# Optimization experiments

Hardware: AMD Instinct MI355X
Metric: run time of the kernel (lower is better)

Reference implementation:

```python
"""Hybrid decoder layer (Hymba-style parallel head groups) with macaron SwiGLU FFNs.

Input  x: (BATCH, SEQ, D_MODEL) float32.
16 learned meta tokens are prepended, giving a length L = SEQ + 16 stream.
Per layer:
  x += 1/2 * SwiGLU(RMSNorm(x))                      (macaron half-step FFN #1)
  h  = RMSNorm(x); p = h @ w_in                       (single combined projection, 2560 columns)
     columns [0:512)    -> diff-attention queries (4 heads x 2 maps x 64)
     columns [512:1024) -> diff-attention keys    (4 heads x 2 maps x 64)
     columns [1024:1536)-> diff-attention values  (4 heads x 128)
     columns [1536:2560)-> Conformer conv GLU input (2 x 512 channels)
  a  = causal differential attention with rotary (theta 1e4, full 64-dim heads)
  c  = GLU -> causal depthwise conv (width 31) -> channel LayerNorm -> swish
  x += concat([a, c]) @ w_out                         (single output projection)
  x += 1/2 * SwiGLU(RMSNorm(x))                      (macaron half-step FFN #2)
Final RMSNorm; meta positions are dropped.
Output: (BATCH, SEQ, D_MODEL).
"""
import math
import jax, jax.numpy as jnp
from jax import lax

D_MODEL = 1024
BATCH = 4
SEQ = 8192
DEPTH = 1

N_META = 16
D_ATTN = D_MODEL // 2
D_CONV = D_MODEL // 2
D_MIX = D_ATTN + D_CONV
HEAD_DIM = 64
N_DIFF_HEADS = D_ATTN // (2 * HEAD_DIM)
CONV_WIDTH = 31
D_FF = 2816
ROPE_THETA = 10000.0
Q_BLOCK = 128
NORM_EPS = 1e-5
D_IN_PROJ = 3 * D_ATTN + 2 * D_CONV


def rmsnorm(x, g):
    xf = x.astype(jnp.float32)
    y = xf * lax.rsqrt(jnp.mean(xf * xf, axis=-1, keepdims=True) + NORM_EPS)
    return (y * g.astype(jnp.float32)).astype(x.dtype)


def swiglu_ffn(x, w_gate, w_up, w_down):
    return (jax.nn.silu(x @ w_gate) * (x @ w_up)) @ w_down


def rope_tables(length):
    pos = jnp.arange(length, dtype=jnp.float32)
    inv_freq = ROPE_THETA ** (-jnp.arange(0, HEAD_DIM, 2, dtype=jnp.float32) / HEAD_DIM)
    ang = pos[:, None] * inv_freq[None, :]
    return jnp.cos(ang), jnp.sin(ang)


def apply_rope(x, cos, sin):
    half = HEAD_DIM // 2
    x1, x2 = x[..., :half], x[..., half:]
    return jnp.concatenate([x1 * cos - x2 * sin, x2 * cos + x1 * sin], axis=-1)


def diff_attention(q, k, v, lam, subln_w, lambda_init):
    """Causal differential attention.
    q, k: (B, L, 2*H*HEAD_DIM) -> 2H sub-heads (head h uses sub-heads 2h, 2h+1)
    v:    (B, L, H*2*HEAD_DIM)
    returns (B, L, D_ATTN)
    """
    B, L, _ = q.shape
    H = N_DIFF_HEADS
    n_blk = -(-L // Q_BLOCK)
    Lp = n_blk * Q_BLOCK
    pad = ((0, 0), (0, Lp - L), (0, 0))
    q = jnp.pad(q, pad).reshape(B, Lp, 2 * H, HEAD_DIM).transpose(0, 2, 1, 3).astype(jnp.float32)
    k = jnp.pad(k, pad).reshape(B, Lp, 2 * H, HEAD_DIM).transpose(0, 2, 1, 3).astype(jnp.float32)
    v = jnp.pad(v, pad).reshape(B, Lp, H, 2 * HEAD_DIM).transpose(0, 2, 1, 3).astype(jnp.float32)
    cos, sin = rope_tables(Lp)
    q = apply_rope(q, cos, sin) * (HEAD_DIM ** -0.5)
    k = apply_rope(k, cos, sin)
    kpos = jnp.arange(Lp)

    def block(i):
        start = i * Q_BLOCK
        qb = lax.dynamic_slice_in_dim(q, start, Q_BLOCK, axis=2)
        s = jnp.einsum('bhqd,bhkd->bhqk', qb, k)
        qpos = start + jnp.arange(Q_BLOCK)
        s = jnp.where(kpos[None, :] <= qpos[:, None], s, -jnp.inf)
        p = jax.nn.softmax(s, axis=-1).reshape(B, H, 2, Q_BLOCK, Lp)
        p = p[:, :, 0] - lam * p[:, :, 1]
        return jnp.einsum('bhqk,bhkv->bhqv', p, v)

    o = lax.map(block, jnp.arange(n_blk))
    o = o.transpose(1, 0, 3, 2, 4).reshape(B, Lp, H, 2 * HEAD_DIM)[:, :L]
    o = rmsnorm(o, subln_w) * (1.0 - lambda_init)
    return o.reshape(B, L, D_ATTN)


def conformer_conv(u, conv_w, conv_b, ln_g, ln_b):
    """u: (B, L, 2*D_CONV) pointwise-projected input -> (B, L, D_CONV)."""
    a, g = jnp.split(u, 2, axis=-1)
    z = a * jax.nn.sigmoid(g)
    z = lax.conv_general_dilated(
        z, conv_w[:, None, :].astype(z.dtype), window_strides=(1,),
        padding=[(CONV_WIDTH - 1, 0)],
        dimension_numbers=('NWC', 'WIO', 'NWC'),
        feature_group_count=D_CONV) + conv_b
    zf = z.astype(jnp.float32)
    mu = jnp.mean(zf, axis=-1, keepdims=True)
    var = jnp.mean(jnp.square(zf - mu), axis=-1, keepdims=True)
    zf = (zf - mu) * lax.rsqrt(var + NORM_EPS) * ln_g.astype(jnp.float32) + ln_b.astype(jnp.float32)
    return jax.nn.silu(zf).astype(u.dtype)


def setup_inputs(seed: int = 0) -> dict:
    key = jax.random.key(seed)
    ks = jax.random.split(key, 24)
    f32 = jnp.float32

    def nrm(k, shape, scale):
        return jax.random.normal(k, shape, f32) * scale

    def gain(k, shape):
        return 1.0 + 0.02 * jax.random.normal(k, shape, f32)

    return {
        "x": jax.random.normal(ks[0], (BATCH, SEQ, D_MODEL), f32),
        "meta_tokens": nrm(ks[1], (N_META, D_MODEL), 1.0),
        "ffn1_norm": gain(ks[2], (DEPTH, D_MODEL)),
        "ffn1_w_gate": nrm(ks[3], (DEPTH, D_MODEL, D_FF), D_MODEL ** -0.5),
        "ffn1_w_up": nrm(ks[4], (DEPTH, D_MODEL, D_FF), D_MODEL ** -0.5),
        "ffn1_w_down": nrm(ks[5], (DEPTH, D_FF, D_MODEL), D_FF ** -0.5),
        "mix_norm": gain(ks[6], (DEPTH, D_MODEL)),
        "w_in": nrm(ks[7], (DEPTH, D_MODEL, D_IN_PROJ), D_MODEL ** -0.5),
        "lambda_q1": nrm(ks[8], (DEPTH, HEAD_DIM), 0.1),
        "lambda_k1": nrm(ks[9], (DEPTH, HEAD_DIM), 0.1),
        "lambda_q2": nrm(ks[10], (DEPTH, HEAD_DIM), 0.1),
        "lambda_k2": nrm(ks[11], (DEPTH, HEAD_DIM), 0.1),
        "subln_w": gain(ks[12], (DEPTH, 2 * HEAD_DIM)),
        "conv_w": nrm(ks[13], (DEPTH, CONV_WIDTH, D_CONV), CONV_WIDTH ** -0.5),
        "conv_b": nrm(ks[14], (DEPTH, D_CONV), 0.02),
        "conv_ln_g": gain(ks[15], (DEPTH, D_CONV)),
        "conv_ln_b": nrm(ks[16], (DEPTH, D_CONV), 0.02),
        "w_out": nrm(ks[17], (DEPTH, D_MIX, D_MODEL), D_MIX ** -0.5),
        "ffn2_norm": gain(ks[18], (DEPTH, D_MODEL)),
        "ffn2_w_gate": nrm(ks[19], (DEPTH, D_MODEL, D_FF), D_MODEL ** -0.5),
        "ffn2_w_up": nrm(ks[20], (DEPTH, D_MODEL, D_FF), D_MODEL ** -0.5),
        "ffn2_w_down": nrm(ks[21], (DEPTH, D_FF, D_MODEL), D_FF ** -0.5),
        "final_norm": gain(ks[22], (D_MODEL,)),
    }


def reference(x, meta_tokens, ffn1_norm, ffn1_w_gate, ffn1_w_up, ffn1_w_down,
              mix_norm, w_in, lambda_q1, lambda_k1, lambda_q2, lambda_k2, subln_w,
              conv_w, conv_b, conv_ln_g, conv_ln_b, w_out,
              ffn2_norm, ffn2_w_gate, ffn2_w_up, ffn2_w_down, final_norm):
    B = x.shape[0]
    meta = jnp.broadcast_to(meta_tokens.astype(x.dtype)[None], (B, N_META, D_MODEL))
    h_res = jnp.concatenate([meta, x], axis=1)

    for l in range(DEPTH):
        h = rmsnorm(h_res, ffn1_norm[l])
        h_res = h_res + 0.5 * swiglu_ffn(h, ffn1_w_gate[l], ffn1_w_up[l], ffn1_w_down[l])

        h = rmsnorm(h_res, mix_norm[l])
        proj = h @ w_in[l]
        q, k, v, u = jnp.split(proj, [D_ATTN, 2 * D_ATTN, 3 * D_ATTN], axis=-1)
        lambda_init = 0.8 - 0.6 * math.exp(-0.3 * l)
        lam = (jnp.exp(jnp.sum(lambda_q1[l].astype(jnp.float32) * lambda_k1[l].astype(jnp.float32)))
               - jnp.exp(jnp.sum(lambda_q2[l].astype(jnp.float32) * lambda_k2[l].astype(jnp.float32)))
               + lambda_init)
        a = diff_attention(q, k, v, lam, subln_w[l], lambda_init).astype(h_res.dtype)
        c = conformer_conv(u, conv_w[l], conv_b[l], conv_ln_g[l], conv_ln_b[l])
        h_res = h_res + jnp.concatenate([a, c], axis=-1) @ w_out[l]

        h = rmsnorm(h_res, ffn2_norm[l])
        h_res = h_res + 0.5 * swiglu_ffn(h, ffn2_w_gate[l], ffn2_w_up[l], ffn2_w_down[l])

    y = rmsnorm(h_res, final_norm)
    return y[:, N_META:]
```

## Files before the change

kernel.hip:

```cpp
#include <hip/hip_runtime.h>
#include <stdint.h>
#include <math.h>
#include <cstdio>
#include <cstdint>

typedef unsigned short bf16_t;
__device__ __forceinline__ float bf2f(bf16_t v) { return __uint_as_float(((unsigned)v) << 16); }
__device__ __forceinline__ bf16_t f2bf(float f) { unsigned u = __float_as_uint(f); return (bf16_t)((u + 0x7fffu + ((u >> 16) & 1u)) >> 16); }

constexpr int NB = 4, S = 8192, D = 1024, NMETA = 16, LSEQ = S + NMETA;
constexpr int M = NB * S;
constexpr int MP = M + 256;
constexpr int RALL = M + NMETA;
constexpr int DFF = 2816, DIN = 2560, DA = 512, DC = 512, HD = 64, NH = 4, CW = 31;
constexpr float EPS = 1e-5f;
constexpr float C2 = 0.125f * 1.4426950408889634f;
constexpr float LAMBDA_INIT = 0.2f;

constexpr size_t MiB = 1u << 20;
constexpr size_t WS_CTL = 0;
constexpr size_t WS_ROPE = 1 * MiB;
constexpr size_t WS_SS = 4 * MiB;
constexpr size_t WS_W = 6 * MiB;
constexpr size_t WS_XR = 48 * MiB;
// ... 757 lines not shown
  for(;t+5<NT;t+=2){
    STEP(pB0,pB1,pA0,pA1,t,true,true,true);     WAIT_BAR(2); RESC(); ROT();
    STEP(pA0,pA1,pB0,pB1,t+1,true,true,true);   WAIT_BAR(2); RESC(); ROT();
  }
  #undef CMASK
  #define CMASK(P0,P1,t) do{int jb_=(t)-(NT-4); if(jb_>=0)cmask(P0,P1,jb_,qrel,hi);}while(0)
  #define ENDW(tt) do{ if((tt)+3<NT){WAIT_BAR(2);} else if((tt)+2<NT){WAIT_BAR(1);} else {WAIT_BAR(0);} }while(0)
  for(;t+1<NT;t+=2){
    STEP(pB0,pB1,pA0,pA1,t,(t+3<NT),(t+1<NT),(t+1<NT));       ENDW(t);   RESC(); ROT();
    STEP(pA0,pA1,pB0,pB1,t+1,(t+4<NT),(t+2<NT),(t+2<NT));     ENDW(t+1); RESC(); ROT();
  }
  { float sacc=pA0[0]+pA0[1]; _Pragma("unroll") for(int r=2;r<16;++r)sacc+=pA0[r]; _Pragma("unroll") for(int r=0;r<16;++r)sacc+=pA1[r]; l_reg+=sacc;
    pw0=(u32x4){PKW(pA0,0),PKW(pA0,2),PKW(pA0,4),PKW(pA0,6)};pw1=(u32x4){PKW(pA0,8),PKW(pA0,10),PKW(pA0,12),PKW(pA0,14)};pw2=(u32x4){PKW(pA1,0),PKW(pA1,2),PKW(pA1,4),PKW(pA1,6)};pw3=(u32x4){PKW(pA1,8),PKW(pA1,10),PKW(pA1,12),PKW(pA1,14)};
    SBAR(); pv(o,vb0+sl_prev,PAF(0),PAF(1),PAF(2),PAF(3)); }
  #undef PKW
  #undef PAF
  #undef VFR
  #undef PIN
  #undef MX3
  #undef GAPA
  #undef GAPB
  #undef EX
  #undef VRD
  #undef KRD
  #undef STEP
  #undef ENDW
  int eh=hi,er=r32,el=lane; asm volatile("":"+v"(eh),"+v"(er),"+v"(el));
  {auto rr=__builtin_amdgcn_permlane32_swap(__float_as_uint(l_reg),__float_as_uint(l_reg),false,false);l_reg=__uint_as_float(rr[0])+__uint_as_float(rr[1]);}
  if(eh==0)wsf[32+er]=l_reg;asm volatile("s_waitcnt lgkmcnt(0)":::"memory");
  float* sc=A.SC+(size_t)A.vh*(QB*64)+(size_t)(wid*QBLK)*64;
  if(A.mode==0){
    #pragma unroll
    for(int r=0;r<16;++r){const int orow=crow(r,eh); const float rl=__builtin_amdgcn_rcpf(wsf[32+orow]);
      #pragma unroll
      for(int d0=0;d0<2;++d0)sc[orow*64+d0*32+er]=o[d0][r]*rl;}
  } else {
    const float lam=A.lam;
    float q[16];
    #pragma unroll
    for(int r=0;r<16;++r){const int orow=crow(r,eh); const float rl=__builtin_amdgcn_rcpf(wsf[32+orow]); float qq=0.f;
      #pragma unroll
      for(int d0=0;d0<2;++d0){ const float d=sc[orow*64+d0*32+er]-lam*(o[d0][r]*rl); o[d0][r]=d; qq+=d*d; }
      q[r]=half_sum(qq);}
    if(A.mode==1){
      #pragma unroll
      for(int r=0;r<16;++r){const int orow=crow(r,eh);
        #pragma unroll
        for(int d0=0;d0<2;++d0)sc[orow*64+d0*32+er]=o[d0][r];
        if(er==0)wsf[64+orow]=q[r];}
    } else {
      asm volatile("s_waitcnt lgkmcnt(0)":::"memory");
      float rn[16];
      #pragma unroll
      for(int r=0;r<16;++r)rn[r]=rsqrtf((q[r]+wsf[64+crow(r,eh)])*(1.f/128.f)+1e-5f)*0.8f;
      const float* sc0=A.SC+(size_t)(wid*QBLK)*64;
      bf16*stg=(bf16*)(shm+LDS_OST)+wid*2048;
      bf16*Ow=A.Ow+(long)(wid*QBLK)*OPITCH;
      #pragma unroll
      for(int half=0;half<2;++half){
        const float w0=A.subw[half*64+er],w1=A.subw[half*64+32+er];
        #pragma unroll
        for(int r=0;r<16;++r){const int orow=crow(r,eh);
          const float v0=half==0?sc0[orow*64+er]:o[0][r], v1=half==0?sc0[orow*64+32+er]:o[1][r];
          stg[orow*64+er]=__float2bfloat16(v0*rn[r]*w0); stg[orow*64+32+er]=__float2bfloat16(v1*rn[r]*w1);}
        asm volatile("s_waitcnt lgkmcnt(0)":::"memory");
        #pragma unroll
        for(int i=0;i<4;++i){const int row=i*8+(el>>3),ch=el&7; const u32x4 v=*(const u32x4*)(stg+row*64+ch*8); *(u32x4*)(Ow+(long)row*OPITCH+half*64+ch*8)=v;}
        asm volatile("s_waitcnt lgkmcnt(0)":::"memory");
      }
    }
  }
  asm volatile("s_waitcnt vmcnt(0) lgkmcnt(0)\n\ts_barrier":::"memory");
  #undef DMA_K
  #undef DMA_V
  #undef DMA_K0
  #undef DMA_V0
  #undef CMASK
  #undef START
  #undef RESC
  #undef ROT
}
constexpr int ATTN_LDS_BYTES=LDS_BYTES;
#undef SBAR
#undef WAIT_BAR
}

constexpr int NWAVES = 8;
constexpr int N_PHASES = 9;

constexpr size_t WS_WGU1 = WS_W, WS_WD1 = WS_WGU1 + 11 * MiB, WS_WIN = WS_WD1 + 6 * MiB, WS_WO = WS_WIN + 5 * MiB, WS_WGU2 = WS_WO + 2 * MiB, WS_WD2 = WS_WGU2 + 11 * MiB;
static_assert(WS_WD2 + 6 * MiB <= WS_XR, "weight copies fit below XR");
constexpr size_t WS_SC = 440 * MiB;
static_assert(WS_END <= WS_SC && WS_SC + 256 * (size_t)131072 <= 512 * MiB, "scratch map");
constexpr size_t CTL_ZERO_BYTES = 256 * 1024;
constexpr int CW_TMO = 0, CW_CODE = 1, CW_LAM = 1024, CW_BAR = 4096;

constexpr int RING_OFF = 0, RING_BYTES = 131072;
constexpr int CONVRED_OFF = RING_BYTES;
constexpr int LDSCTL_OFF = RING_BYTES + 512, MISC_OFF = LDSCTL_OFF + 320;
constexpr int LDS_BYTES = 147456;
static_assert(MISC_OFF + 128 <= LDS_BYTES, "LDS map");

#define GAS __attribute__((address_space(1)))
#define LAS __attribute__((address_space(3)))
typedef unsigned short bf16;
typedef unsigned v4u __attribute__((ext_vector_type(4)));
typedef float f32x4 __attribute__((ext_vector_type(4)));
typedef GAS unsigned gu32;
#define RLX_AGENT __ATOMIC_RELAXED, __HIP_MEMORY_SCOPE_AGENT
#define LDS_WAIT() asm volatile("s_waitcnt lgkmcnt(0)" ::: "memory")
#define VM_WAIT() asm volatile("s_waitcnt vmcnt(0)" ::: "memory")
__device__ __forceinline__ unsigned pk2(float lo, float hi) { return (unsigned)f2bf(lo) | ((unsigned)f2bf(hi) << 16); }

#define XB_TMO      128
#define XB_XCNT(j)  (256  + 64 * (j))
#define XB_XSUB(j)  (1280 + 64 * (j))
#define XB_XGEN(j)  (2304 + 64 * (j))
#define XB_TOP      3328
#define XB_TOPGEN   3392
#define XCD_BAR_WORDS 3456
#define XB_SPIN_CAP (1u << 18)

__device__ __forceinline__ unsigned xb_ld(unsigned* p)              { return __hip_atomic_load(p, __ATOMIC_RELAXED, __HIP_MEMORY_SCOPE_AGENT); }
__device__ __forceinline__ unsigned xb_add(unsigned* p, unsigned v) { return __hip_atomic_fetch_add(p, v, __ATOMIC_RELAXED, __HIP_MEMORY_SCOPE_AGENT); }
__device__ __forceinline__ unsigned xb_xcc_id() { return (unsigned)__builtin_amdgcn_s_getreg((3 << 11) | 20) & 0xFu; }
#define XB_SPIN(cond, bar) do { unsigned _sp = 0; while (cond) { __builtin_amdgcn_s_sleep(1); \
    if ((++_sp & 255u) == 0u) { if (xb_ld(&(bar)[XB_TMO])) break; if (_sp > XB_SPIN_CAP) { atomicAdd(&(bar)[XB_TMO], 1u); break; } } } } while (0)

struct XcdBarrier {
    unsigned* bar; unsigned x;
    volatile LAS unsigned* st;
};

__device__ __forceinline__ XcdBarrier xcd_barrier_post(unsigned* bar, volatile LAS unsigned* st) {
    XcdBarrier b; b.bar = bar; b.x = xb_xcc_id(); b.st = st;
    if (threadIdx.x == 0) (void)xb_add(&bar[XB_XCNT(b.x)], 1u);
    return b;
}
__device__ __forceinline__ void xcd_barrier_complete(unsigned* bar, unsigned x, unsigned& nloc, unsigned& nx) {
    const unsigned G = gridDim.x * gridDim.y * gridDim.z;
    unsigned sum, cnt, mine, sp = 0u;
    for (;;) {
        sum = 0u; cnt = 0u; mine = 0u;
#pragma unroll
        for (unsigned j = 0; j < 16; ++j) { const unsigned c = xb_ld(&bar[XB_XCNT(j)]); sum += c; cnt += (c > 0u) ? 1u : 0u; mine = (j == x) ? c : mine; }
        if (sum == G) break;
        __builtin_amdgcn_s_sleep(1);
        if ((++sp & 255u) == 0u) { if (xb_ld(&bar[XB_TMO])) break; if (sp > XB_SPIN_CAP) { atomicAdd(&bar[XB_TMO], 1u); break; } }
    }
    nloc = mine > 0u ? mine : 1u; nx = cnt > 0u ? cnt : 1u;
}

__device__ __forceinline__ void xcd_barrier(const XcdBarrier& b) {
    asm volatile("s_waitcnt vmcnt(0)" ::: "memory");
    __syncthreads();
    if (threadIdx.x == 0) {
        unsigned* bar = b.bar;
        __builtin_amdgcn_s_waitcnt(0);
        unsigned nloc = b.st[0], nx = b.st[1];
        if (nloc == 0u) { xcd_barrier_complete(bar, b.x, nloc, nx); b.st[0] = nloc; b.st[1] = nx; }
        const unsigned old = xb_add(&bar[XB_XSUB(b.x)], 1u);
        const unsigned gen = old / nloc;
        if (old + 1u == (gen + 1u) * nloc) {
            __builtin_amdgcn_fence(__ATOMIC_RELEASE, "agent");
            asm volatile("s_waitcnt vmcnt(0)" ::: "memory");
            const unsigned og = xb_add(&bar[XB_TOP], 1u);
            const unsigned tg = og / nx;
            if (og + 1u == (tg + 1u) * nx) xb_add(&bar[XB_TOPGEN], 1u);
            else XB_SPIN(xb_ld(&bar[XB_TOPGEN]) == tg, bar);
            __builtin_amdgcn_fence(__ATOMIC_ACQUIRE, "agent");
            xb_add(&bar[XB_XGEN(b.x)], 1u);
            asm volatile("s_waitcnt vmcnt(0)" ::: "memory");
        } else {
            XB_SPIN(xb_ld(&bar[XB_XGEN(b.x)]) == gen, bar);
            __builtin_amdgcn_fence(__ATOMIC_ACQUIRE, "agent");
            asm volatile("s_waitcnt vmcnt(0)" ::: "memory");
        }
    }
    __syncthreads();
}


__device__ __forceinline__ void p0_transpose_item(const float* W, int K, int N, const float* gain, bf16* WT, int dst_row0, LAS float* scr, int kb, int nb, int lane) {
    const int k0 = 64 * kb, n0 = 32 * nb;
#pragma unroll 8
    for (int i = 0; i < 32; ++i) { const int kk = 2 * i + (lane >> 5); const float g = gain ? gain[k0 + kk] : 1.0f; scr[kk * 33 + (lane & 31)] = W[(size_t)(k0 + kk) * N + n0 + (lane & 31)] * g; }
    LDS_WAIT(); asm volatile("" ::: "memory");
    const int c = lane & 7;
#pragma unroll
    for (int j = 0; j < 4; ++j) { const int n = (lane >> 3) + 8 * j; const LAS float* s = scr + (8 * c) * 33 + n;
        v4u o; o.x = pk2(s[0 * 33], s[1 * 33]); o.y = pk2(s[2 * 33], s[3 * 33]); o.z = pk2(s[4 * 33], s[5 * 33]); o.w = pk2(s[6 * 33], s[7 * 33]);
        *(GAS v4u*)(WT + (size_t)(dst_row0 + n) * K + k0 + 8 * c) = o; }
    LDS_WAIT(); asm volatile("" ::: "memory");
}
__device__ __forceinline__ int map_gu(int n, int up) { return 256 * (n >> 7) + 128 * up + (n & 127); }
__device__ __forceinline__ int map_in(int c) {
    if (c < 1024) { const int base = c & 512, cc = c & 511, s = cc >> 6, half = (cc >> 5) & 1, d = cc & 31; return base + 256 * (s >> 2) + 128 * half + 32 * (s & 3) + d; }
    if (c < 1536) return c;
    const int j = (c - 1536) & 511, g = (c - 1536) >> 9; return 1536 + 256 * (j >> 7) + 128 * g + (j & 127);
}

struct Ptrs {
    const float *x, *meta, *f1n, *f1g, *f1u, *f1d, *mixn, *win, *lq1, *lk1, *lq2, *lk2, *subw, *cw, *cb, *clg, *clb, *wout, *f2n, *f2g, *f2u, *f2d, *fng;
    float* out; unsigned char* ws;
};

__device__ __forceinline__ void p0_prologue(const Ptrs& P, LAS unsigned char* lds, int vcu, int G, int wave, int lane, int tid) {
    unsigned char* ws = P.ws;
    LAS float* scr = (LAS float*)(lds + RING_OFF + wave * 16384);
    const int gw = vcu * NWAVES + wave, NGW = G * NWAVES;
    constexpr int I_GU = (D / 64) * (DFF / 32), I_DN = (DFF / 64) * (D / 32), I_IN = (D / 64) * (DIN / 32), I_O = (D / 64) * (D / 32);
    constexpr int NITEMS = 4 * I_GU + 2 * I_DN + I_IN + I_O;
    for (int it = gw; it < NITEMS; it += NGW) {
        int r = it;
        if (r < 2 * I_GU) { const int up = r >= I_GU; r -= up * I_GU; const int nb = r % (DFF / 32), kb = r / (DFF / 32);
            p0_transpose_item(up ? P.f1u : P.f1g, D, DFF, P.f1n, (bf16*)(ws + WS_WGU1), map_gu(32 * nb, up), scr, kb, nb, lane); continue; } r -= 2 * I_GU;
        if (r < 2 * I_GU) { const int up = r >= I_GU; r -= up * I_GU; const int nb = r % (DFF / 32), kb = r / (DFF / 32);
            p0_transpose_item(up ? P.f2u : P.f2g, D, DFF, P.f2n, (bf16*)(ws + WS_WGU2), map_gu(32 * nb, up), scr, kb, nb, lane); continue; } r -= 2 * I_GU;
        if (r < I_DN) { const int nb = r % (D / 32), kb = r / (D / 32); p0_transpose_item(P.f1d, DFF, D, nullptr, (bf16*)(ws + WS_WD1), 32 * nb, scr, kb, nb, lane); continue; } r -= I_DN;
        if (r < I_DN) { const int nb = r % (D / 32), kb = r / (D / 32); p0_transpose_item(P.f2d, DFF, D, nullptr, (bf16*)(ws + WS_WD2), 32 * nb, scr, kb, nb, lane); continue; } r -= I_DN;
        if (r < I_IN) { const int nb = r % (DIN / 32), kb = r / (DIN / 32); p0_transpose_item(P.win, D, DIN, P.mixn, (bf16*)(ws + WS_WIN), map_in(32 * nb), scr, kb, nb, lane); continue; } r -= I_IN;
        { const int nb = r % (D / 32), kb = r / (D / 32); p0_transpose_item(P.wout, D, D, nullptr, (bf16*)(ws + WS_WO), 32 * nb, scr, kb, nb, lane); }
    }
    bf16* XB = (bf16*)(ws + WS_XB); float* XR = (float*)(ws + WS_XR); float* ss = (float*)(ws + WS_SS);
    for (int m = gw; m < RALL; m += NGW) {
        const float* src = m < M ? P.x + (size_t)m * D : P.meta + (size_t)(m - M) * D;
        const GAS f32x4* xr = (const GAS f32x4*)src + lane;
        f32x4 v[4]; float s = 0.f;
#pragma unroll
        for (int j = 0; j < 4; ++j) { v[j] = xr[64 * j]; s += (v[j].x * v[j].x + v[j].y * v[j].y) + (v[j].z * v[j].z + v[j].w * v[j].w); }
        s = wave_sum(s);
        GAS unsigned long long* o8 = (GAS unsigned long long*)(XB + (size_t)m * D) + lane;
#pragma unroll
        for (int j = 0; j < 4; ++j) o8[64 * j] = (unsigned long long)pk2(v[j].x, v[j].y) | ((unsigned long long)pk2(v[j].z, v[j].w) << 32);
        if (m >= M) {
#pragma unroll
            for (int j = 0; j < 4; ++j) ((GAS f32x4*)(XR + (size_t)m * D) + lane)[64 * j] = v[j];
        }
        if (lane == 0) ss[m] = s;
    }
    const int gt = vcu * NWAVES * 64 + tid, NGT = G * NWAVES * 64;
    for (int i = gt; i < 3 * MP; i += NGT) ss[MP + i] = 0.f;
    float2* rope = (float2*)(ws + WS_ROPE);
    for (int idx = gt; idx < LSEQ * 32; idx += NGT) {
        const int pos = idx >> 5, i = idx & 31;
        const double inv = exp2(-(double)i * (13.287712379549449 / 32.0));
        double sn, cs; nv::sincos_d((double)pos * inv, sn, cs);
        rope[idx] = make_float2((float)cs, (float)sn);
    }
    if (gt == 0) {
        float a = 0.f, b = 0.f;
        for (int i = 0; i < HD; ++i) { a += P.lq1[i] * P.lk1[i]; b += P.lq2[i] * P.lk2[i]; }
        ((float*)(ws + WS_CTL))[CW_LAM] = expf(a) - expf(b) + LAMBDA_INIT;
    }
}

template <int P, int PEND> struct ConvIn {
    static __device__ __forceinline__ void run(float (&y)[64], const float (&w)[CW], const bf16* Zc, int b, int t0) {
        const int tt = t0 - (CW - 1) + P;
        const int row = tt >= 0 ? b * S + tt : (tt >= -NMETA ? M + NMETA + tt : -1);
        const float z = row >= 0 ? bf2f(Zc[(size_t)row * 512]) : 0.f;
#pragma unroll
        for (int j = 0; j < CW; ++j) { constexpr int dummy = 0; (void)dummy; const int t = P - j; if (t >= 0 && t < 64) y[t] = fmaf(w[j], z, y[t]); }
        ConvIn<P + 1, PEND>::run(y, w, Zc, b, t0);
    }
};
template <int PEND> struct ConvIn<PEND, PEND> { static __device__ __forceinline__ void run(float (&)[64], const float (&)[CW], const bf16*, int, int) {} };
__device__ __forceinline__ void conv_chunk(int chunk, const Ptrs& P, LAS unsigned char* lds, int tid, int wave, int lane) {
    const bf16* Z = (const bf16*)(P.ws + WS_Z); bf16* AC = (bf16*)(P.ws + WS_AC);
    LAS float* tile = (LAS float*)(lds + RING_OFF);
    LAS float* red = (LAS float*)(lds + CONVRED_OFF);
    const int c = tid, m0 = chunk * 64, b = m0 >> 13, t0 = m0 & 8191;
    float w[CW];
#pragma unroll
    for (int j = 0; j < CW; ++j) w[j] = P.cw[j * DC + c];
    float y[64]; const float bias = P.cb[c];
#pragma unroll
    for (int t = 0; t < 64; ++t) y[t] = bias;
    ConvIn<0, 64 + CW - 1>::run(y, w, Z + c, b, t0);
#pragma unroll
    for (int t = 0; t < 64; ++t) tile[t * 512 + c] = y[t];
    LDS_WAIT(); __syncthreads();
#pragma unroll
    for (int i = 0; i < 8; ++i) {
        const int t = wave * 8 + i; float v[8]; float s = 0.f;
#pragma unroll
        for (int k = 0; k < 8; ++k) { v[k] = tile[t * 512 + k * 64 + lane]; s += v[k]; }
        const float mu = wave_sum(s) * (1.f / DC); float q = 0.f;
#pragma unroll
        for (int k = 0; k < 8; ++k) { const float d = v[k] - mu; q += d * d; }
        const float rstd = rsqrtf(wave_sum(q) * (1.f / DC) + EPS);
        if (lane == 0) { red[2 * t] = mu; red[2 * t + 1] = rstd; }
    }
    LDS_WAIT(); __syncthreads();
    const float g = P.clg[c], be = P.clb[c];
#pragma unroll
    for (int t = 0; t < 64; ++t) {
        const float v = (y[t] - red[2 * t]) * red[2 * t + 1] * g + be;
        AC[(size_t)(m0 + t) * 1024 + 512 + c] = f2bf(v * pg8::fast_sigmoid(v));
    }
    LDS_WAIT(); __syncthreads();
}

struct Args { const float* in[23]; float* out; unsigned char* ws; int ph_lo, ph_hi, li, pad; };
__global__ void __launch_bounds__(NWAVES * 64, 2) mega_fwd(Args args) {
    extern __shared__ __attribute__((aligned(16))) unsigned char lds_raw[];
    LAS unsigned char* lds = (LAS unsigned char*)lds_raw;
    volatile LAS unsigned* MISC = (volatile LAS unsigned*)(lds + MISC_OFF);
#define PHASE_TID() int tid_ = threadIdx.x; asm volatile("" : "+v"(tid_)); const int tid = tid_, lane = tid & 63, wave = __builtin_amdgcn_readfirstlane(tid >> 6); (void)lane; (void)wave
    const int G = gridDim.x, bx = blockIdx.x, vcu = (G % 8 == 0) ? (bx % 8) * (G / 8) + bx / 8 : bx;
    Ptrs P;
    P.x = args.in[0]; P.meta = args.in[1]; P.f1n = args.in[2]; P.f1g = args.in[3]; P.f1u = args.in[4]; P.f1d = args.in[5]; P.mixn = args.in[6]; P.win = args.in[7];
    P.lq1 = args.in[8]; P.lk1 = args.in[9]; P.lq2 = args.in[10]; P.lk2 = args.in[11]; P.subw = args.in[12]; P.cw = args.in[13]; P.cb = args.in[14]; P.clg = args.in[15]; P.clb = args.in[16];
    P.wout = args.in[17]; P.f2n = args.in[18]; P.f2g = args.in[19]; P.f2u = args.in[20]; P.f2d = args.in[21]; P.fng = args.in[22]; P.out = args.out; P.ws = args.ws;
    unsigned char* ws = args.ws;
    gu32* ctl = (gu32*)(ws + WS_CTL);
    { PHASE_TID(); for (int u = tid; u < (LDS_BYTES - LDSCTL_OFF) / 4; u += NWAVES * 64) ((LAS unsigned*)(lds + LDSCTL_OFF))[u] = 0u; }
    __syncthreads();
    const int lo = args.ph_lo, hi = args.ph_hi;
    XcdBarrier bar; bar.bar = (unsigned*)(ctl + CW_BAR) + args.li * XCD_BAR_WORDS; bar.x = 0; bar.st = nullptr;
    if (hi - lo > 1) bar = xcd_barrier_post((unsigned*)(ctl + CW_BAR) + args.li * XCD_BAR_WORDS, MISC + 8);
#ifndef BUILD_MASK
#define BUILD_MASK 0x1FF
#endif
#define IN(k) ((((BUILD_MASK) >> (k)) & 1) && lo <= (k) && (k) < hi)
#define BOTH(k) (IN(k) && IN((k) + 1))
#define GRID_BAR() xcd_barrier(bar)
    float* ss = (float*)(ws + WS_SS);
    bf16* XB = (bf16*)(ws + WS_XB); float* XR = (float*)(ws + WS_XR); bf16* ACT = (bf16*)(ws + WS_BIG);
    bf16* Qb = (bf16*)(ws + WS_Q); bf16* Kb = (bf16*)(ws + WS_K); bf16* Vb = (bf16*)(ws + WS_V); bf16* Zb = (bf16*)(ws + WS_Z); bf16* AC = (bf16*)(ws + WS_AC);

    if (IN(0)) { { PHASE_TID(); p0_prologue(P, lds, vcu, G, wave, lane, tid); } if (BOTH(0)) GRID_BAR(); }

    if (IN(1)) {
        pg8::Gemm g{XB, (const bf16*)(ws + WS_WGU1), M, 2 * DFF, D}; pg8::StaticOrder So; So.init(M, 2 * DFF, G, bx);
        pg8::EpiGU E{ACT, DFF, ss};
        pg8::gemm_phase<pg8::EpiGU, pg8::StaticOrder, PG8_ALIGN, PG8_SP2>(lds + RING_OFF, g, So, E);
        if (BOTH(1)) GRID_BAR();
    }
    if (IN(2)) {
        pg8::Gemm g{ACT, (const bf16*)(ws + WS_WD1), M, D, DFF}; pg8::StaticOrder So; So.init(M, D, G, bx);
        pg8::EpiRes E{P.x, XR, XB, ss + MP, 0.5f, D};
        pg8::gemm_phase<pg8::EpiRes, pg8::StaticOrder, PG8_ALIGN, PG8_SP2>(lds + RING_OFF, g, So, E);
        if (BOTH(2)) GRID_BAR();
    }
    if (IN(3)) {
        if (bx == 0) { PHASE_TID();
            for (int i = tid; i < 48 * 512 / 8; i += NWAVES * 64) { ((GAS v4u*)(Kb + (size_t)(M + NMETA) * 512))[i] = (v4u){0u, 0u, 0u, 0u}; ((GAS v4u*)(Vb + (size_t)(M + NMETA) * 512))[i] = (v4u){0u, 0u, 0u, 0u}; }
        }
        pg8::Gemm g{XB, (const bf16*)(ws + WS_WIN), M, DIN, D}; pg8::StaticOrder So; So.init(M, DIN, G, bx);
        pg8::EpiIn E{Qb, Kb, Vb, Zb, ss + MP, (const float*)(ws + WS_ROPE), C2};
        pg8::gemm_phase<pg8::EpiIn, pg8::StaticOrder, PG8_ALIGN, PG8_SP2>(lds + RING_OFF, g, So, E);
        if (BOTH(3)) GRID_BAR();
    }
    if (IN(4)) {
        static_assert(attn_body::ATTN_LDS_BYTES <= RING_BYTES, "attention LDS fits the ring region");
        const float lam = ((const float*)(ws + WS_CTL))[CW_LAM];
        float* SC = (float*)(ws + WS_SC) + (size_t)bx * (2 * 256 * 64);
#ifndef NO_ATTN
        for (int vu = vcu; vu < 256; vu += G) {
            const int bh = vu >> 4, b = bh >> 2, h = bh & 3, s16 = vu & 15;
            for (int i = 0; i < 2; ++i) {
                const int qb = i == 0 ? s16 : 31 - s16;
                for (int pass = 0; pass < 4; ++pass) {
                    const int sh = pass >> 1, vh = pass & 1, s = 2 * h + sh;
                    attn_body::PassArgs A;
                    A.Qw = (const attn_body::bf16*)Qb + ((size_t)b * S + 256 * qb) * 512 + s * 64;
                    A.Kreal = (const attn_body::bf16*)Kb + ((size_t)b * S) * 512 + s * 64; A.Kmeta = (const attn_body::bf16*)Kb + (size_t)M * 512 + s * 64;
                    A.Vreal = (const attn_body::bf16*)Vb + ((size_t)b * S) * 512 + h * 128 + vh * 64; A.Vmeta = (const attn_body::bf16*)Vb + (size_t)M * 512 + h * 128 + vh * 64;
                    A.SC = SC; A.Ow = (attn_body::bf16*)AC + ((size_t)b * S + 256 * qb) * 1024 + h * 128; A.subw = P.subw; A.lam = lam;
                    A.qb = qb; A.vh = vh; A.mode = sh == 0 ? 0 : (vh == 0 ? 1 : 2);
                    attn_body::attn_pass<8>(A, (char*)lds_raw + RING_OFF);
                }
            }
        }
#endif
#ifndef NO_CONV
        { PHASE_TID(); for (int ch = vcu; ch < M / 64; ch += G) conv_chunk(ch, P, lds, tid, wave, lane); }
#endif
        if (BOTH(4)) GRID_BAR();
    }
    if (IN(5)) {
        pg8::Gemm g{AC, (const bf16*)(ws + WS_WO), M, D, D}; pg8::StaticOrder So; So.init(M, D, G, bx);
        pg8::EpiRes E{XR, XR, XB, ss + 2 * MP, 1.0f, D};
        pg8::gemm_phase<pg8::EpiRes, pg8::StaticOrder, PG8_ALIGN, PG8_SP2>(lds + RING_OFF, g, So, E);
        if (BOTH(5)) GRID_BAR();
    }
    if (IN(6)) {
        pg8::Gemm g{XB, (const bf16*)(ws + WS_WGU2), M, 2 * DFF, D}; pg8::StaticOrder So; So.init(M, 2 * DFF, G, bx);
        pg8::EpiGU E{ACT, DFF, ss + 2 * MP};
        pg8::gemm_phase<pg8::EpiGU, pg8::StaticOrder, PG8_ALIGN, PG8_SP2>(lds + RING_OFF, g, So, E);
        if (BOTH(6)) GRID_BAR();
    }
    if (IN(7)) {
        pg8::Gemm g{ACT, (const bf16*)(ws + WS_WD2), M, D, DFF}; pg8::StaticOrder So; So.init(M, D, G, bx);
        pg8::EpiRes E{XR, P.out, nullptr, ss + 3 * MP, 0.5f, D};
        pg8::gemm_phase<pg8::EpiRes, pg8::StaticOrder, PG8_ALIGN, PG8_SP2>(lds + RING_OFF, g, So, E);
        if (BOTH(7)) GRID_BAR();
    }
    if (IN(8)) {
        PHASE_TID(); const int gw = vcu * NWAVES + wave, NGW = G * NWAVES; const float* ss4 = ss + 3 * MP;
        f32x4 gv[4];
#pragma unroll
        for (int j = 0; j < 4; ++j) gv[j] = ((const GAS f32x4*)P.fng + lane)[64 * j];
        for (int m = gw; m < M; m += NGW) {
            const float rs = rsqrtf(ss4[m] * (1.f / D) + EPS);
            GAS f32x4* o = (GAS f32x4*)(P.out + (size_t)m * D) + lane;
#pragma unroll
            for (int j = 0; j < 4; ++j) { f32x4 v = o[64 * j]; v = v * gv[j] * rs; o[64 * j] = v; }
        }
    }
#undef IN
#undef BOTH
#undef GRID_BAR
}

#ifndef FUSED_MASK
#define FUSED_MASK 0x1FF
#endif
#ifndef META_NAIVE
#define META_NAIVE 1
#endif
extern "C" void kernel_launch(void* const* d_in, const int* in_sizes, int n_in, void* d_out, int out_size, void* d_ws, size_t ws_size, hipStream_t stream) {
    (void)in_sizes; (void)n_in; (void)out_size;
    static int grid = 0;
    if (grid == 0) {
        if (ws_size < 512 * MiB) { fprintf(stderr, "kernel_launch: workspace %zu < 512 MiB; nothing launched\n", ws_size); grid = -1; return; }
        int dev = 0, cus = 0, per_cu = 0;
        if (hipGetDevice(&dev) != hipSuccess || hipDeviceGetAttribute(&cus, hipDeviceAttributeMultiprocessorCount, dev) != hipSuccess) { grid = -1; return; }
        if (hipFuncSetAttribute((const void*)mega_fwd, hipFuncAttributeMaxDynamicSharedMemorySize, LDS_BYTES) != hipSuccess) { fprintf(stderr, "kernel_launch: hipFuncSetAttribute failed\n"); grid = -1; return; }
        if (hipOccupancyMaxActiveBlocksPerMultiprocessor(&per_cu, (const void*)mega_fwd, NWAVES * 64, LDS_BYTES) != hipSuccess || per_cu < 1) fprintf(stderr, "kernel_launch: occupancy query reports %d\n", per_cu);
        (void)hipGetLastError();
        grid = cus;
    }
    if (grid < 0) return;
    const float* const* in = (const float* const*)d_in;
    unsigned char* ws = (unsigned char*)d_ws; float* out = (float*)d_out;
    float* lamp = (float*)(ws + WS_CTL) + CW_LAM; float2* rope = (float2*)(ws + WS_ROPE);
    float* ss1 = (float*)(ws + WS_SS); float* ss2 = ss1 + MP; float* ss3 = ss2 + MP; float* ss4 = ss3 + MP;
    float* XR = (float*)(ws + WS_XR); bf16_t* XB = (bf16_t*)(ws + WS_XB); bf16_t* ACT = (bf16_t*)(ws + WS_BIG);
    bf16_t* Q = (bf16_t*)(ws + WS_Q); bf16_t* Kb = (bf16_t*)(ws + WS_K); bf16_t* Vb = (bf16_t*)(ws + WS_V); bf16_t* Z = (bf16_t*)(ws + WS_Z); bf16_t* AC = (bf16_t*)(ws + WS_AC);
    (void)hipMemsetAsync(ws + WS_CTL, 0, CTL_ZERO_BYTES, stream);
    Args a{};
    for (int i = 0; i < 23; ++i) a.in[i] = in[i];
    a.out = out; a.ws = ws;
    const int rt_all = (RALL + 63) / 64, rt_m = M / 64;
    int li = 0;
    for (int ph = 0; ph < N_PHASES;) {
        if ((FUSED_MASK >> ph) & 1) {
            int hi = ph + 1;
            if (!META_NAIVE) while (hi < N_PHASES && ((FUSED_MASK >> hi) & 1)) ++hi;
            else while (hi < N_PHASES && ((FUSED_MASK >> hi) & 1) && !(hi >= 2 && hi <= 4)) ++hi;
            a.ph_lo = ph; a.ph_hi = hi; a.li = li++;
            hipLaunchKernelGGL(mega_fwd, dim3(grid), dim3(NWAVES * 64), LDS_BYTES, stream, a);
            if (META_NAIVE) for (int p = ph; p < hi; ++p) {
                if (p == 1) nv::k_gemm_gu<<<dim3(DFF / 64, 1), 256, 0, stream>>>(XB, in[3], in[4], in[2], ss1, ACT, RALL, M);
                if (p == 2) { nv::k_gemm_res<<<dim3(D / 64, 1), 256, 0, stream>>>(ACT, DFF, in[5], in[0], in[1], 0.5f, XR, XB, RALL, M); nv::k_rowss<<<4, 256, 0, stream>>>(XR, ss2, RALL, M); }
                if (p == 3) nv::k_gemm_in<<<dim3(32, 1), 256, 0, stream>>>(XB, in[7], in[6], ss2, rope, Q, Kb, Vb, Z, RALL, M);
            }
            ph = hi; continue;
        }
        switch (ph) {
        case 0: nv::k_prep_rows<<<(RALL + 3) / 4, 256, 0, stream>>>(in[0], in[1], XB, XR, ss1); nv::k_prep_misc<<<(LSEQ * 32 + 255) / 256, 256, 0, stream>>>(rope, lamp, in[8], in[9], in[10], in[11]); break;
        case 1: nv::k_gemm_gu<<<dim3(DFF / 64, rt_all), 256, 0, stream>>>(XB, in[3], in[4], in[2], ss1, ACT, RALL, 0); break;
        case 2: nv::k_gemm_res<<<dim3(D / 64, rt_all), 256, 0, stream>>>(ACT, DFF, in[5], in[0], in[1], 0.5f, XR, XB, RALL, 0); nv::k_rowss<<<(RALL + 3) / 4, 256, 0, stream>>>(XR, ss2, RALL, 0); break;
        case 3: nv::k_gemm_in<<<dim3(32, rt_all), 256, 0, stream>>>(XB, in[7], in[6], ss2, rope, Q, Kb, Vb, Z, RALL, 0); break;
        case 4: nv::k_attn<<<dim3(S / 64, NH, NB), 256, 0, stream>>>(Q, Kb, Vb, in[12], lamp, AC); nv::k_conv<<<M, 256, 0, stream>>>(Z, in[13], in[14], in[15], in[16], AC); break;
        case 5: nv::k_gemm_res<<<dim3(D / 64, rt_m), 256, 0, stream>>>(AC, D, in[17], XR, XR, 1.0f, XR, XB, M, 0); nv::k_rowss<<<M / 4, 256, 0, stream>>>(XR, ss3, M, 0); break;
        case 6: nv::k_gemm_gu<<<dim3(DFF / 64, rt_m), 256, 0, stream>>>(XB, in[19], in[20], in[18], ss3, ACT, M, 0); break;
        case 7: nv::k_gemm_res<<<dim3(D / 64, rt_m), 256, 0, stream>>>(ACT, DFF, in[21], XR, XR, 0.5f, out, nullptr, M, 0); nv::k_rowss<<<M / 4, 256, 0, stream>>>(out, ss4, M, 0); break;
        case 8: nv::k_final<<<M / 4, 256, 0, stream>>>(out, ss4, in[22]); break;
        }
        ++ph;
    }
}
```

Baseline: 2.565 ms.

## Fold meta-token row GEMMs into the fused megakernel phases with MFMA tasks

```diff
diff --git a/kernel.hip b/kernel.hip
--- a/kernel.hip
+++ b/kernel.hip
@@ -1083,6 +1083,61 @@
     LDS_WAIT(); __syncthreads();
 }
 
+
+typedef short mbf16x8 __attribute__((ext_vector_type(8)));
+template <int MODE  >
+__device__ __forceinline__ void meta_task(int task, const bf16* Ameta, int K, const bf16* Bt, const Ptrs& P, LAS unsigned char* lds) {
+    int tid_ = threadIdx.x; asm volatile("" : "+v"(tid_));
+    const int tid = tid_, lane = tid & 63, wave = __builtin_amdgcn_readfirstlane(tid >> 6);
+    const int pn = (task >> 3) + (MODE == 2 ? 2 : 0), j0 = task & 7, r0 = 256 * pn + 16 * j0;
+    const int kw = K >> 3, kbeg = wave * kw;
+    f32x4 acc0 = {0.f, 0.f, 0.f, 0.f}, acc1 = {0.f, 0.f, 0.f, 0.f};
+    const bf16* ap = Ameta + (size_t)(lane & 15) * K + kbeg + 8 * (lane >> 4);
+    const bf16* b0p = Bt + (size_t)(r0 + (lane & 15)) * K + kbeg + 8 * (lane >> 4);
+    const bf16* b1p = b0p + (size_t)128 * K;
+    for (int ks = 0; ks < kw; ks += 32) {
+        const mbf16x8 a = *(const mbf16x8*)(ap + ks), b0 = *(const mbf16x8*)(b0p + ks), b1 = *(const mbf16x8*)(b1p + ks);
+        acc0 = __builtin_amdgcn_mfma_f32_16x16x32_bf16(a, b0, acc0, 0, 0, 0);
+        acc1 = __builtin_amdgcn_mfma_f32_16x16x32_bf16(a, b1, acc1, 0, 0, 0);
+    }
+    LAS float* red = (LAS float*)(lds + RING_OFF);
+    *(LAS f32x4*)(red + (wave * 64 + lane) * 8) = acc0; *(LAS f32x4*)(red + (wave * 64 + lane) * 8 + 4) = acc1;
+    LDS_WAIT(); __syncthreads();
+    if (tid < 256) {
+        const int l2 = tid >> 2, reg = tid & 3; float v0 = 0.f, v1 = 0.f;
+#pragma unroll
+        for (int w = 0; w < 8; ++w) { v0 += red[(w * 64 + l2) * 8 + reg]; v1 += red[(w * 64 + l2) * 8 + 4 + reg]; }
+        const int row = (l2 >> 4) * 4 + reg, col = l2 & 15, jj = 16 * j0 + col;
+        unsigned char* ws = P.ws; const float* ss = (const float*)(ws + WS_SS);
+        if (MODE == 0) {
+            const float rs = rsqrtf(ss[M + row] * (1.f / D) + EPS), g = v0 * rs, up = v1 * rs;
+            ((bf16*)(ws + WS_BIG))[(size_t)(M + row) * DFF + 128 * pn + jj] = f2bf(g * pg8::fast_sigmoid(g) * up);
+        } else if (MODE == 1) {
+            float* XR = (float*)(ws + WS_XR); bf16* XB = (bf16*)(ws + WS_XB);
+            const int n0 = r0 + col, n1 = n0 + 128;
+            const float o0 = P.meta[row * D + n0] + 0.5f * v0, o1 = P.meta[row * D + n1] + 0.5f * v1;
+            XR[(size_t)(M + row) * D + n0] = o0; XR[(size_t)(M + row) * D + n1] = o1;
+            XB[(size_t)(M + row) * D + n0] = f2bf(o0); XB[(size_t)(M + row) * D + n1] = f2bf(o1);
+            float q = o0 * o0 + o1 * o1;
+            q += __shfl_xor(q, 4); q += __shfl_xor(q, 8); q += __shfl_xor(q, 16); q += __shfl_xor(q, 32);
+            if (lane < 4) atomicAdd((float*)(ws + WS_SS) + MP + M + row, q);
+        } else {
+            const float rs = rsqrtf(ss[MP + M + row] * (1.f / D) + EPS), x0 = v0 * rs, x1 = v1 * rs;
+            if (pn < 4) {
+                const int sh = (pn & 1) * 4 + (jj >> 5), d = jj & 31; const float2 cs = ((const float2*)(ws + WS_ROPE))[row * 32 + d];
+                bf16* Kb = (bf16*)(ws + WS_K) + (size_t)(M + row) * 512 + sh * 64 + d;
+                Kb[0] = f2bf(x0 * cs.x - x1 * cs.y); Kb[32] = f2bf(x1 * cs.x + x0 * cs.y);
+            } else if (pn < 6) {
+                bf16* Vb = (bf16*)(ws + WS_V) + (size_t)(M + row) * 512 + (pn - 4) * 256 + jj;
+                Vb[0] = f2bf(x0); Vb[128] = f2bf(x1);
+            } else {
+                ((bf16*)(ws + WS_Z))[(size_t)(M + row) * 512 + (pn - 6) * 128 + jj] = f2bf(x0 * pg8::fast_sigmoid(x1));
+            }
+        }
+    }
+    LDS_WAIT(); __syncthreads();
+}
+
 struct Args { const float* in[23]; float* out; unsigned char* ws; int ph_lo, ph_hi, li, pad; };
 __global__ void __launch_bounds__(NWAVES * 64, 2) mega_fwd(Args args) {
     extern __shared__ __attribute__((aligned(16))) unsigned char lds_raw[];
@@ -1114,12 +1169,14 @@
     if (IN(0)) { { PHASE_TID(); p0_prologue(P, lds, vcu, G, wave, lane, tid); } if (BOTH(0)) GRID_BAR(); }
 
     if (IN(1)) {
+        for (int task = bx; task < 22 * 8; task += G) meta_task<0>(task, XB + (size_t)M * D, D, (const bf16*)(ws + WS_WGU1), P, lds);
         pg8::Gemm g{XB, (const bf16*)(ws + WS_WGU1), M, 2 * DFF, D}; pg8::StaticOrder So; So.init(M, 2 * DFF, G, bx);
         pg8::EpiGU E{ACT, DFF, ss};
         pg8::gemm_phase<pg8::EpiGU, pg8::StaticOrder, PG8_ALIGN, PG8_SP2>(lds + RING_OFF, g, So, E);
         if (BOTH(1)) GRID_BAR();
     }
     if (IN(2)) {
+        for (int task = bx; task < 4 * 8; task += G) meta_task<1>(task, ACT + (size_t)M * DFF, DFF, (const bf16*)(ws + WS_WD1), P, lds);
         pg8::Gemm g{ACT, (const bf16*)(ws + WS_WD1), M, D, DFF}; pg8::StaticOrder So; So.init(M, D, G, bx);
         pg8::EpiRes E{P.x, XR, XB, ss + MP, 0.5f, D};
         pg8::gemm_phase<pg8::EpiRes, pg8::StaticOrder, PG8_ALIGN, PG8_SP2>(lds + RING_OFF, g, So, E);
@@ -1129,6 +1186,7 @@
         if (bx == 0) { PHASE_TID();
             for (int i = tid; i < 48 * 512 / 8; i += NWAVES * 64) { ((GAS v4u*)(Kb + (size_t)(M + NMETA) * 512))[i] = (v4u){0u, 0u, 0u, 0u}; ((GAS v4u*)(Vb + (size_t)(M + NMETA) * 512))[i] = (v4u){0u, 0u, 0u, 0u}; }
         }
+        for (int task = G - 1 - bx; task < 8 * 8; task += G) meta_task<2>(task, XB + (size_t)M * D, D, (const bf16*)(ws + WS_WIN), P, lds);
         pg8::Gemm g{XB, (const bf16*)(ws + WS_WIN), M, DIN, D}; pg8::StaticOrder So; So.init(M, DIN, G, bx);
         pg8::EpiIn E{Qb, Kb, Vb, Zb, ss + MP, (const float*)(ws + WS_ROPE), C2};
         pg8::gemm_phase<pg8::EpiIn, pg8::StaticOrder, PG8_ALIGN, PG8_SP2>(lds + RING_OFF, g, So, E);
@@ -1200,7 +1258,7 @@
 #define FUSED_MASK 0x1FF
 #endif
 #ifndef META_NAIVE
-#define META_NAIVE 1
+#define META_NAIVE 0
 #endif
 extern "C" void kernel_launch(void* const* d_in, const int* in_sizes, int n_in, void* d_out, int out_size, void* d_ws, size_t ws_size, hipStream_t stream) {
     (void)in_sizes; (void)n_in; (void)out_size;
```

New measurement: 2.189 ms. 14.7% less time.
